# Performance work log

Hardware: AMD Instinct MI355X
Metric: run time of the kernel (lower is better)

The kernel has to match this reference:

```python
import jax, jax.numpy as jnp
from jax import lax
import numpy as np

D_MODEL = 1024
BATCH = 16
SEQ = 2048
DEPTH = 4
DEC_BATCH = 4
DEC_SEQ = 4096

GRID_W = 64
BRANCH_W = 256
N_BRANCH = 4
HEAD_DIM = 64
ATTN_SCALE = HEAD_DIM ** -0.5
NA_HEADS = BRANCH_W // HEAD_DIM
NA_KH = 8
NA_KW = 16
NA_QB = 16
NA_KSPAN = 32
HG_HEADS = 4
HG_DK = BRANCH_W // HG_HEADS
HG_CHUNK = 64
SG_GROUPS = 4
SG_CHUNK = 128
DIL_HEADS = BRANCH_W // HEAD_DIM
DIL_CONFIGS = ((128, 1), (512, 4), (2048, 16))
D_FF = -(-8 * D_MODEL // (3 * 256)) * 256
IN_SIZES = (3 * BRANCH_W,
            BRANCH_W, BRANCH_W, BRANCH_W, BRANCH_W, BRANCH_W,
            2 * BRANCH_W,
            3 * BRANCH_W)
IN_WIDTH = sum(IN_SIZES)
NEG = -1e30
EPS = 1e-6


def _rms_norm(x, g):
    xf = x.astype(jnp.float32)
    y = xf * lax.rsqrt(jnp.mean(xf * xf, axis=-1, keepdims=True) + EPS)
    return (y * g.astype(jnp.float32)).astype(x.dtype)


def _heads(t, n):
    return t.reshape(t.shape[0], t.shape[1], n, -1)


def _alibi_slopes(n):
    start = 2.0 ** (-8.0 / n)
    return np.array([start ** (h + 1) for h in range(n)], np.float32)


def _neighbourhood_attention(q, k, v, rpb):
    B, L, H, hd = q.shape
    rows = L // GRID_W
    kh = min(NA_KH, rows)
    ncb = GRID_W // NA_QB
    r = np.arange(rows)
    row_idx = np.clip(r - kh // 2, 0, rows - kh)[:, None] + np.arange(kh)[None, :]
    qcol = np.arange(GRID_W).reshape(ncb, NA_QB)
    col0 = np.clip(np.arange(ncb) * NA_QB - NA_KW // 2, 0, GRID_W - NA_KSPAN)
    col_idx = col0[:, None] + np.arange(NA_KSPAN)[None, :]
    win0 = np.clip(qcol - NA_KW // 2, 0, GRID_W - NA_KW)
    kc = col_idx[:, None, :]
    col_valid = (kc >= win0[..., None]) & (kc < win0[..., None] + NA_KW)
    row_off = row_idx - r[:, None] + NA_KH - 1
    col_off = np.clip(kc - qcol[..., None], -(NA_KW - 1), NA_KW - 1) + NA_KW - 1
    bias = rpb[:, row_off[:, None, None, :, None], col_off[None, :, :, None, :]]
    bias = jnp.where(col_valid[None, None, :, :, None, :], bias.astype(jnp.float32), NEG)
    qg = q.reshape(B, rows, ncb, NA_QB, H, hd)
    kg = k.reshape(B, rows, GRID_W, H, hd)[:, row_idx][:, :, :, col_idx]
    vg = v.reshape(B, rows, GRID_W, H, hd)[:, row_idx][:, :, :, col_idx]
    s = jnp.einsum('brnqhd,brknjhd->bhrnqkj', qg, kg, preferred_element_type=jnp.float32) * ATTN_SCALE + bias[None]
    p = jax.nn.softmax(s.reshape(B, H, rows, ncb, NA_QB, kh * NA_KSPAN), axis=-1).reshape(s.shape)
    o = jnp.einsum('bhrnqkj,brknjhd->brnqhd', p.astype(v.dtype), vg)
    return o.reshape(B, L, H, hd)


def _hgrn2_scan(q, k, logf, v):
    B, L, H, dk = q.shape
    dv = v.shape[-1]
    C = HG_CHUNK
    nc = L // C

    def chunks(t):
        return t.reshape(B, nc, C, H, t.shape[-1]).transpose(1, 0, 3, 2, 4)

    qc, kc, gc, vc = chunks(q), chunks(k), chunks(logf), chunks(v)
    A = jnp.cumsum(gc, axis=3)
    lower = np.tril(np.ones((C, C), bool))[:, :, None]

    def step(S, inp):
        qi, ki, ai, vi = inp
        diff = ai[:, :, :, None, :] - ai[:, :, None, :, :]
        decay = jnp.where(lower, jnp.exp(jnp.where(lower, diff, 0.0)), 0.0)
        att = jnp.einsum('bhti,bhtsi,bhsi->bhts', qi, decay, ki)
        o = jnp.einsum('bhts,bhsj->bhtj', att, vi) + jnp.einsum('bhti,bhij->bhtj', qi * jnp.exp(ai), S)
        a_last = ai[:, :, -1, :]
        k_dec = ki * jnp.exp(a_last[:, :, None, :] - ai)
        S = S * jnp.exp(a_last)[..., None] + jnp.einsum('bhsi,bhsj->bhij', k_dec, vi)
        return S, o

    S0 = jnp.zeros((B, H, dk, dv), jnp.float32)
    _, o = lax.scan(step, S0, (qc, kc, A, vc))
    return o.transpose(1, 0, 3, 2, 4).reshape(B, L, H, dv)


def _hgrn2_bidirectional(f_fwd, f_bwd, q_pre, i_pre, g_pre, lb, gnorm):
    B, L, _ = q_pre.shape
    f32 = jnp.float32
    q = jax.nn.silu(_heads(q_pre, HG_HEADS).astype(f32))
    v = _heads(i_pre, HG_HEADS).astype(f32)

    def gates(f_pre, lbd):
        x = _heads(f_pre, HG_HEADS).astype(f32)
        lbd = lbd.reshape(HG_HEADS, HG_DK)
        f = lbd + (1.0 - lbd) * jax.nn.sigmoid(x)
        kk = (1.0 - lbd) * jax.nn.sigmoid(-x)
        return kk, jnp.log(f)

    k_f, lf_f = gates(f_fwd, lb[0])
    k_b, lf_b = gates(f_bwd, lb[1])
    flip = lambda t: jnp.flip(t, axis=1)
    o = _hgrn2_scan(q, k_f, lf_f, v) + flip(_hgrn2_scan(flip(q), flip(k_b), flip(lf_b), flip(v)))
    o = o * lax.rsqrt(jnp.mean(o * o, axis=-1, keepdims=True) + EPS)
    return o.reshape(B, L, BRANCH_W) * gnorm.astype(f32) * jax.nn.silu(g_pre.astype(f32))


def _spatial_gating(uv, ln_g, ln_b, w_s, b_s):
    B, L, _ = uv.shape
    z = jax.nn.gelu(uv.astype(jnp.float32))
    u, v = jnp.split(z, 2, axis=-1)
    mu = jnp.mean(v, axis=-1, keepdims=True)
    var = jnp.mean(jnp.square(v - mu), axis=-1, keepdims=True)
    v = (v - mu) * lax.rsqrt(var + EPS) * ln_g.astype(jnp.float32) + ln_b.astype(jnp.float32)
    v = v.reshape(B, L // SG_CHUNK, SG_CHUNK, SG_GROUPS, BRANCH_W // SG_GROUPS)
    mixed = jnp.einsum('gts,bnsgc->bntgc', w_s.astype(jnp.float32), v) + b_s.astype(jnp.float32).T[:, :, None]
    return u * mixed.reshape(B, L, BRANCH_W)


def _dilated_group(q, k, v, half, dil, slopes):
    B, L, H, hd = q.shape
    n = L // dil
    blk = half // dil
    nb = -(-n // blk)
    n_pad = nb * blk

    def to_classes(t):
        return t.reshape(B, n, dil, H, hd).transpose(0, 2, 3, 1, 4)

    pad_q = ((0, 0), (0, 0), (0, 0), (0, n_pad - n), (0, 0))
    pad_k = ((0, 0), (0, 0), (0, 0), (blk, n_pad - n + blk), (0, 0))
    qc = jnp.pad(to_classes(q), pad_q).reshape(B, dil, H, nb, blk, hd)

    def key_windows(t):
        tb = jnp.pad(to_classes(t), pad_k).reshape(B, dil, H, nb + 2, blk, hd)
        return jnp.concatenate([tb[:, :, :, :-2], tb[:, :, :, 1:-1], tb[:, :, :, 2:]], axis=4)

    kw, vw = key_windows(k), key_windows(v)
    qi = np.arange(n_pad).reshape(nb, blk)
    ki = (np.arange(nb)[:, None] - 1) * blk + np.arange(3 * blk)[None, :]
    step = ki[:, None, :] - qi[:, :, None]
    valid = (np.abs(step) <= blk) & (ki[:, None, :] >= 0) & (ki[:, None, :] < n)
    dist = (np.abs(step) * dil).astype(np.float32)
    bias = jnp.where(valid[None], -slopes[:, None, None, None] * dist[None], NEG)
    s = jnp.einsum('bchnqd,bchnkd->bchnqk', qc, kw, preferred_element_type=jnp.float32) * ATTN_SCALE + bias[None, None]
    m = jnp.max(s, axis=-1)
    e = jnp.exp(s - m[..., None])
    den = jnp.sum(e, axis=-1)
    o = jnp.einsum('bchnqk,bchnkd->bchnqd', e, vw.astype(jnp.float32)) / den[..., None]

    def from_classes(t):
        t = t.reshape(B, dil, H, n_pad, *t.shape[5:])[:, :, :, :n]
        t = jnp.moveaxis(t, 3, 1)
        return t.reshape(B, L, H, *t.shape[4:])

    return from_classes(o), from_classes(m), from_classes(den)


def _dilated_attention(q, k, v):
    slopes = jnp.asarray(_alibi_slopes(DIL_HEADS))
    outs, maxes, dens = [], [], []
    for window, dil in DIL_CONFIGS:
        o, m, d = _dilated_group(q, k, v, window // 2, dil, slopes)
        outs.append(o); maxes.append(m); dens.append(d)
    ms = jnp.stack(maxes)
    wts = jnp.stack(dens) * jnp.exp(ms - jnp.max(ms, axis=0))
    wts = wts / jnp.sum(wts, axis=0)
    return jnp.einsum('gblh,gblhd->blhd', wts, jnp.stack(outs))


def _token_mixer(h, w_in, w_gate, b_gate, w_branch, w_o, na_rpb, lb, hg_gnorm, sg_ln_g, sg_ln_b, sg_w, sg_b):
    B, L, _ = h.shape
    proj = h @ w_in
    cuts = [int(i) for i in np.cumsum(IN_SIZES)[:-1]]
    na_qkv, hg_ff, hg_fb, hg_q, hg_i, hg_g, sg_uv, dl_qkv = jnp.split(proj, cuts, axis=-1)
    nq, nk, nv = jnp.split(na_qkv, 3, axis=-1)
    y_na = _neighbourhood_attention(_heads(nq, NA_HEADS), _heads(nk, NA_HEADS), _heads(nv, NA_HEADS), na_rpb)
    y_hg = _hgrn2_bidirectional(hg_ff, hg_fb, hg_q, hg_i, hg_g, lb, hg_gnorm)
    y_sg = _spatial_gating(sg_uv, sg_ln_g, sg_ln_b, sg_w, sg_b)
    dq, dk, dv = jnp.split(dl_qkv, 3, axis=-1)
    y_dl = _dilated_attention(_heads(dq, DIL_HEADS), _heads(dk, DIL_HEADS), _heads(dv, DIL_HEADS))
    branches = (y_na.reshape(B, L, BRANCH_W), y_hg, y_sg, y_dl.reshape(B, L, BRANCH_W))
    merged = jnp.zeros_like(h)
    for bi in range(N_BRANCH):
        gate = jax.nn.sigmoid(h @ w_gate[bi] + b_gate[bi])
        merged = merged + gate * (branches[bi].astype(h.dtype) @ w_branch[bi])
    return merged @ w_o


def _swiglu(h, wg, wu, wd):
    return (jax.nn.silu(h @ wg) * (h @ wu)) @ wd


def _trunk(x, c, w_ada, b_ada, g_norm_mix, g_norm_ffn, w_in, w_gate, b_gate, w_branch, w_o,
           na_rpb, hg_lb, hg_gnorm, sg_ln_g, sg_ln_b, sg_w, sg_b, w_ffn_gate, w_ffn_up, w_ffn_down, g_final):
    lb_soft = jax.nn.softmax(hg_lb.astype(jnp.float32), axis=1)
    lower_bounds = jnp.cumsum(lb_soft, axis=1) - lb_soft[:, :1]
    cs = jax.nn.silu(c)
    for l in range(DEPTH):
        mod = cs @ w_ada[l] + b_ada[l]
        sh1, sc1, g1, sh2, sc2, g2 = [m[:, None, :] for m in jnp.split(mod, 6, axis=-1)]
        h = _rms_norm(x, g_norm_mix[l]) * (1 + sc1) + sh1
        y = _token_mixer(h, w_in[l], w_gate[l], b_gate[l], w_branch[l], w_o[l], na_rpb[l], lower_bounds[:, l],
                         hg_gnorm[l], sg_ln_g[l], sg_ln_b[l], sg_w[l], sg_b[l])
        x = x + (g1 * y).astype(x.dtype)
        h = _rms_norm(x, g_norm_ffn[l]) * (1 + sc2) + sh2
        x = x + (g2 * _swiglu(h, w_ffn_gate[l], w_ffn_up[l], w_ffn_down[l])).astype(x.dtype)
    return _rms_norm(x, g_final)


def setup_inputs(seed: int = 0) -> dict:
    key = jax.random.key(seed)
    ks = jax.random.split(key, 32)
    nrm = lambda i, shape, s: jax.random.normal(ks[i], shape, jnp.float32) * s
    D = D_MODEL
    return {
        "x_prompt": nrm(0, (BATCH, SEQ, D), 1.0),
        "x_sample": nrm(1, (DEC_BATCH, DEC_SEQ, D), 1.0),
        "c_prompt": nrm(2, (BATCH, D), 1.0),
        "c_sample": nrm(3, (DEC_BATCH, D), 1.0),
        "w_ada": nrm(4, (DEPTH, D, 6 * D), 0.5 * D ** -0.5),
        "b_ada": nrm(5, (DEPTH, 6 * D), 0.01),
        "g_norm_mix": 1.0 + nrm(6, (DEPTH, D), 0.1),
        "g_norm_ffn": 1.0 + nrm(7, (DEPTH, D), 0.1),
        "w_in": nrm(8, (DEPTH, D, IN_WIDTH), D ** -0.5),
        "w_gate": nrm(9, (DEPTH, N_BRANCH, D, D), D ** -0.5),
        "b_gate": nrm(10, (DEPTH, N_BRANCH, D), 0.01),
        "w_branch": nrm(11, (DEPTH, N_BRANCH, BRANCH_W, D), BRANCH_W ** -0.5),
# ... rest of the reference not shown
```

## Files before the change

kernel.hip:

```cpp
#include <hip/hip_runtime.h>
#include <hip/hip_cooperative_groups.h>
#include <cstdio>
#include <cstdint>
namespace cg = cooperative_groups;

#define LAS __attribute__((address_space(3)))
typedef unsigned short bf16_t;
typedef short bf16x8 __attribute__((ext_vector_type(8)));
typedef float f32x4 __attribute__((ext_vector_type(4)));
typedef unsigned u32x4 __attribute__((ext_vector_type(4)));
typedef unsigned u32x2 __attribute__((ext_vector_type(2)));

constexpr int DM = 1024, TC = 16384, NCHUNK = 3, NIN = 3328, DFF = 2816, NLAYER = 4, NB = 20;
constexpr int P_NAQ = 0, P_NAK = 256, P_NAV = 512, P_FF = 768, P_FB = 1024, P_HQ = 1280, P_HI = 1536, P_HGATE = 1792, P_SU = 2048, P_SV = 2304, P_DQ = 2560, P_DK = 2816, P_DV = 3072;
constexpr float EPSV = 1e-6f;
constexpr int LDS_BYTES = 147456;
constexpr int NTHR = 512;

constexpr size_t OFF_CTL = 0;
constexpr size_t OFF_MOD = 16384;
constexpr size_t SZ_MOD = (size_t)NB * NLAYER * 6144 * 4;
constexpr size_t OFF_MODP = OFF_MOD + SZ_MOD;
constexpr size_t OFF_WIN = OFF_MODP + 8 * SZ_MOD;
constexpr size_t OFF_WG = OFF_WIN + (size_t)NLAYER * NIN * DM * 2;
// ... 363 lines not shown
#pragma unroll
        for (int j = 0; j < 4; ++j) { v[j] = xr[64 * j]; s += (v[j][0] * v[j][0] + v[j][1] * v[j][1]) + (v[j][2] * v[j][2] + v[j][3] * v[j][3]); }
        const float rstd = rsqrtf(wave_sum(s) * (1.f / DM) + EPSV);
        if (copy_to) { f32x4* cr = (f32x4*)(copy_to + (size_t)row * DM) + lane;
#pragma unroll
            for (int j = 0; j < 4; ++j) cr[64 * j] = v[j]; }
        const f32x4* gr = (const f32x4*)g + lane;
        const f32x4* shr = (const f32x4*)(mod_sh + (size_t)b * (NLAYER * 6144)) + lane;
        const f32x4* scr = (const f32x4*)(mod_sc + (size_t)b * (NLAYER * 6144)) + lane;
        u32x2* o = (u32x2*)(H + (size_t)row * DM) + lane;
#pragma unroll
        for (int j = 0; j < 4; ++j) { const f32x4 gg = gr[64 * j], sh = shr[64 * j], sc = scr[64 * j];
            const f32x4 y = v[j] * rstd * gg * (sc + 1.f) + sh;
            u32x2 w; w.x = pk2(y[0], y[1]); w.y = pk2(y[2], y[3]); o[64 * j] = w; }
    }
}
__device__ __forceinline__ void phase_final_norm(float* X, const float* g) {
    const int tid = opaque_tid(), lane = tid & 63, gw = blockIdx.x * 8 + (tid >> 6), NGW = gridDim.x * 8;
    for (int row = gw; row < TC; row += NGW) {
        f32x4* xr = (f32x4*)(X + (size_t)row * DM) + lane;
        f32x4 v[4]; float s = 0.f;
#pragma unroll
        for (int j = 0; j < 4; ++j) { v[j] = xr[64 * j]; s += (v[j][0] * v[j][0] + v[j][1] * v[j][1]) + (v[j][2] * v[j][2] + v[j][3] * v[j][3]); }
        const float rstd = rsqrtf(wave_sum(s) * (1.f / DM) + EPSV);
        const f32x4* gr = (const f32x4*)g + lane;
#pragma unroll
        for (int j = 0; j < 4; ++j) xr[64 * j] = v[j] * rstd * gr[64 * j];
    }
}

struct AttnState { f32x4 o[4]; float m, l; };
constexpr int VT_LD = 40;
constexpr int VT_BYTES = 64 * VT_LD * 2;
template <class TokOfKey>
__device__ __forceinline__ void attn_stage_v(LAS bf16_t* vt, const bf16_t* P, int vcol, int lane, const TokOfKey& tok_of_key) {
#pragma unroll
    for (int i = 0; i < 4; ++i) { const int pc = lane + 64 * i, key = pc >> 3, ch = pc & 7;
        const u32x4 v = *(const u32x4*)(P + (size_t)tok_of_key(key) * NIN + vcol + 8 * ch);
        const int slot = 8 * ((key & 15) >> 2) + 4 * (key >> 4) + (key & 3);
        LAS bf16_t* d = vt + ch * VT_LD + slot;
        d[0 * 8 * VT_LD] = (bf16_t)(v.x & 0xffffu); d[1 * 8 * VT_LD] = (bf16_t)(v.x >> 16);
        d[2 * 8 * VT_LD] = (bf16_t)(v.y & 0xffffu); d[3 * 8 * VT_LD] = (bf16_t)(v.y >> 16);
        d[4 * 8 * VT_LD] = (bf16_t)(v.z & 0xffffu); d[5 * 8 * VT_LD] = (bf16_t)(v.z >> 16);
        d[6 * 8 * VT_LD] = (bf16_t)(v.w & 0xffffu); d[7 * 8 * VT_LD] = (bf16_t)(v.w >> 16); }
}
__device__ __forceinline__ void attn_update(AttnState& st, const float (&s)[2][4], const bool (&valid)[2][4], LAS bf16_t* vt, int fr, int fq) {
    float mx = fmaxf(fmaxf(fmaxf(s[0][0], s[0][1]), fmaxf(s[0][2], s[0][3])), fmaxf(fmaxf(s[1][0], s[1][1]), fmaxf(s[1][2], s[1][3])));
    mx = fmaxf(mx, __shfl_xor(mx, 16)); mx = fmaxf(mx, __shfl_xor(mx, 32));
    const float mn = fmaxf(st.m, mx), alpha = __expf(st.m - mn);
    float pv[2][4]; float ps = 0.f;
#pragma unroll
    for (int t = 0; t < 2; ++t)
#pragma unroll
        for (int r = 0; r < 4; ++r) { pv[t][r] = valid[t][r] ? __expf(s[t][r] - mn) : 0.f; ps += pv[t][r]; }
    st.m = mn; st.l = st.l * alpha + ps;
    union { bf16x8 v; unsigned u[4]; } pf;
    pf.u[0] = pk2(pv[0][0], pv[0][1]); pf.u[1] = pk2(pv[0][2], pv[0][3]); pf.u[2] = pk2(pv[1][0], pv[1][1]); pf.u[3] = pk2(pv[1][2], pv[1][3]);
    __builtin_amdgcn_wave_barrier();
#pragma unroll
    for (int dt = 0; dt < 4; ++dt) {
        const bf16x8 vf = *(const LAS bf16x8*)(vt + ((fr & 7) * 8 + 2 * dt + (fr >> 3)) * VT_LD + 8 * fq);
        st.o[dt] = st.o[dt] * alpha;
        st.o[dt] = MFMA16(vf, pf.v, st.o[dt]);
    }
    __builtin_amdgcn_wave_barrier();
}

__device__ __forceinline__ void na_item(int item, const bf16_t* P, bf16_t* BR, const float* rpb  , int L, LAS unsigned char* lds) {
    const int tid = opaque_tid(), lane = tid & 63, wave = tid >> 6, fr = lane & 15, fq = lane >> 4;
    const int rr = item >> 1, h = (item & 1) * 2 + (wave >> 2), n = wave & 3;
    const int rows = L >> 6, seq = rr / rows, r = rr % rows, seqbase = seq * L;
    const int r0 = min(max(r - 4, 0), rows - 8);
    LAS bf16_t* vt = (LAS bf16_t*)(lds + wave * VT_BYTES);
    const int qtok = seqbase + r * 64 + 16 * n + fr;
    bf16x8 qf[2];
#pragma unroll
    for (int ks = 0; ks < 2; ++ks) qf[ks] = *(const bf16x8*)(P + (size_t)qtok * NIN + P_NAQ + 64 * h + 32 * ks + 8 * fq);
    const int col0 = min(max(16 * n - 8, 0), 32), qcol = 16 * n + fr, win0 = min(max(qcol - 8, 0), 48);
    AttnState st;
#pragma unroll
    for (int dt = 0; dt < 4; ++dt) st.o[dt] = (f32x4){0.f, 0.f, 0.f, 0.f};
    st.m = -1e30f; st.l = 0.f;
    const float* rp = rpb + h * (15 * 31);
    for (int kr = 0; kr < 8; ++kr) {
        const int krow = r0 + kr, rowtok = seqbase + krow * 64 + col0;
        attn_stage_v(vt, P, P_NAV + 64 * h, lane, [&](int key) { return rowtok + key; });
        f32x4 sacc[2];
#pragma unroll
        for (int t = 0; t < 2; ++t) { sacc[t] = (f32x4){0.f, 0.f, 0.f, 0.f};
#pragma unroll
            for (int ks = 0; ks < 2; ++ks) { const bf16x8 kf = *(const bf16x8*)(P + (size_t)(rowtok + 16 * t + fr) * NIN + P_NAK + 64 * h + 32 * ks + 8 * fq);
                sacc[t] = MFMA16(kf, qf[ks], sacc[t]); } }
        const float* rrow = rp + (krow - r + 7) * 31;
        float s[2][4]; bool valid[2][4];
#pragma unroll
        for (int t = 0; t < 2; ++t)
#pragma unroll
            for (int g = 0; g < 4; ++g) { const int kc = col0 + 16 * t + 4 * fq + g; const bool v = (kc >= win0) && (kc < win0 + 16);
                const int ci = min(max(kc - qcol + 15, 0), 30);
                valid[t][g] = v; s[t][g] = v ? sacc[t][g] * 0.125f + rrow[ci] : -1e30f; }
        attn_update(st, s, valid, vt, fr, fq);
    }
    float l = st.l; l += __shfl_xor(l, 16); l += __shfl_xor(l, 32);
    const float inv = 1.f / l;
    bf16_t* orow = BR + (size_t)qtok * DM + 0 + 64 * h + 4 * fq;
#pragma unroll
    for (int dt = 0; dt < 4; ++dt) { u32x2 o; o.x = pk2(st.o[dt][0] * inv, st.o[dt][1] * inv); o.y = pk2(st.o[dt][2] * inv, st.o[dt][3] * inv); *(u32x2*)(orow + 16 * dt) = o; }
}

constexpr int DL_OLD = 68;
constexpr int DL_O_OFF = 8 * VT_BYTES;
constexpr int DL_M_OFF = DL_O_OFF + 256 * DL_OLD * 4;
constexpr int DL_L_OFF = DL_M_OFF + 1024;
__device__ __forceinline__ void dl_item(int item, const bf16_t* P, bf16_t* BR, int L, LAS unsigned char* lds) {
    const int tid = opaque_tid(), lane = tid & 63, wave = tid >> 6, fr = lane & 15, fq = lane >> 4;
    const int sp = item >> 2, h = item & 3;
    const int t0 = sp * 256, seq = t0 / L, seqbase = seq * L, p0 = t0 - seqbase;
    LAS bf16_t* vt = (LAS bf16_t*)(lds + wave * VT_BYTES);
    LAS float* OL = (LAS float*)(lds + DL_O_OFF); LAS float* ML = (LAS float*)(lds + DL_M_OFF); LAS float* LL = (LAS float*)(lds + DL_L_OFF);
    __syncthreads();
    for (int e = tid; e < 256 * DL_OLD; e += NTHR) OL[e] = 0.f;
    if (tid < 256) { ML[tid] = -1e30f; LL[tid] = 0.f; }
    __syncthreads();
    const float slope = (h == 0) ? 0.25f : (h == 1) ? 0.0625f : (h == 2) ? 0.015625f : 0.00390625f;
    for (int cfg = 0; cfg < 3; ++cfg) {
        const int dsh = 2 * cfg, dil = 1 << dsh, n = L >> dsh;
        for (int qi = 0; qi < 2; ++qi) {
            const int qt = 2 * wave + qi;
            const int r = (cfg == 0) ? 0 : (cfg == 1) ? (qt >> 2) : qt;
            const int sub = (cfg == 0) ? qt : (cfg == 1) ? (qt & 3) : 0;
            const int j0 = (p0 >> dsh) + 16 * sub, qj = j0 + fr;
            const int qtok = seqbase + (qj << dsh) + r;
            bf16x8 qf[2];
#pragma unroll
            for (int ks = 0; ks < 2; ++ks) qf[ks] = *(const bf16x8*)(P + (size_t)qtok * NIN + P_DQ + 64 * h + 32 * ks + 8 * fq);
            AttnState st;
#pragma unroll
            for (int dt = 0; dt < 4; ++dt) st.o[dt] = (f32x4){0.f, 0.f, 0.f, 0.f};
            st.m = -1e30f; st.l = 0.f;
            for (int sx = 0; sx < 5; ++sx) {
                const int kb = j0 - 64 + 32 * sx;
                if (kb + 32 <= 0 || kb >= n) continue;
                attn_stage_v(vt, P, P_DV + 64 * h, lane, [&](int key) { const int kj = min(max(kb + key, 0), n - 1); return seqbase + (kj << dsh) + r; });
                f32x4 sacc[2];
#pragma unroll
                for (int t = 0; t < 2; ++t) { sacc[t] = (f32x4){0.f, 0.f, 0.f, 0.f};
                    const int kj = min(max(kb + 16 * t + fr, 0), n - 1); const int ktok = seqbase + (kj << dsh) + r;
#pragma unroll
                    for (int ks = 0; ks < 2; ++ks) { const bf16x8 kf = *(const bf16x8*)(P + (size_t)ktok * NIN + P_DK + 64 * h + 32 * ks + 8 * fq);
                        sacc[t] = MFMA16(kf, qf[ks], sacc[t]); } }
                float s[2][4]; bool valid[2][4];
#pragma unroll
                for (int t = 0; t < 2; ++t)
#pragma unroll
                    for (int g = 0; g < 4; ++g) { const int kj = kb + 16 * t + 4 * fq + g; const int dist = abs(kj - qj);
                        const bool v = (dist <= 64) && (kj >= 0) && (kj < n);
                        valid[t][g] = v; s[t][g] = v ? sacc[t][g] * 0.125f - slope * (float)(dist << dsh) : -1e30f; }
                attn_update(st, s, valid, vt, fr, fq);
            }
            float l = st.l; l += __shfl_xor(l, 16); l += __shfl_xor(l, 32);
            const int ql = ((16 * sub + fr) << dsh) + r;
            const float mo = ML[ql], lo = LL[ql], mn = fmaxf(mo, st.m), a = __expf(mo - mn), b = __expf(st.m - mn);
            LAS float* orow = OL + ql * DL_OLD + 4 * fq;
#pragma unroll
            for (int dt = 0; dt < 4; ++dt) { f32x4 ov = *(LAS f32x4*)(orow + 16 * dt); ov = ov * a + st.o[dt] * b; *(LAS f32x4*)(orow + 16 * dt) = ov; }
            __builtin_amdgcn_wave_barrier();
            if (fq == 0) { ML[ql] = mn; LL[ql] = lo * a + l * b; }
        }
        __syncthreads();
    }
    for (int e = tid; e < 256 * 8; e += NTHR) { const int ql = e >> 3, c8 = e & 7;
        const float inv = 1.f / LL[ql]; const LAS float* orow = OL + ql * DL_OLD + 8 * c8;
        const f32x4 a = *(const LAS f32x4*)orow, b = *(const LAS f32x4*)(orow + 4);
        u32x4 o; o.x = pk2(a[0] * inv, a[1] * inv); o.y = pk2(a[2] * inv, a[3] * inv); o.z = pk2(b[0] * inv, b[1] * inv); o.w = pk2(b[2] * inv, b[3] * inv);
        *(u32x4*)(BR + (size_t)(t0 + ql) * DM + 768 + 64 * h + 8 * c8) = o; }
}

constexpr int SG_WLD = 136, SG_VLD = 136;
constexpr int SG_V_OFF = 128 * SG_WLD * 2;
__device__ __forceinline__ void sg_item(int item, const bf16_t* P, bf16_t* BR, const bf16_t* sgw  , const float* ln_g, const float* ln_b, const float* sgb  , LAS unsigned char* lds) {
    const int tid = opaque_tid(), lane = tid & 63, wave = tid >> 6, fr = lane & 15, fq = lane >> 4;
    const int nc = item >> 2, g = item & 3, t0 = nc * 128;
    LAS bf16_t* WL = (LAS bf16_t*)lds; LAS bf16_t* VT = (LAS bf16_t*)(lds + SG_V_OFF);
    __syncthreads();
    for (int e = tid; e < 128 * 16; e += NTHR) { const int row = e >> 4, c8 = e & 15;
        *(LAS u32x4*)(WL + row * SG_WLD + 8 * c8) = *(const u32x4*)(sgw + ((size_t)g * 128 + row) * 128 + 8 * c8); }
    {
        const int s = tid >> 2, qd = tid & 3;
        const bf16_t* vp = P + (size_t)(t0 + s) * NIN + P_SV + 64 * qd;
        float sum = 0.f, sq = 0.f;
#pragma unroll
// ... 9 lines not shown
            const unsigned ww[4] = {w.x, w.y, w.z, w.w};
#pragma unroll
            for (int j = 0; j < 4; ++j) {
                const int c = 16 * qd + 8 * i + 2 * j, ch = 64 * g + c;
                const float a = (gelu_tanh(bflo(ww[j])) - mean) * rstd * ln_g[ch] + ln_b[ch], b = (gelu_tanh(bfhi(ww[j])) - mean) * rstd * ln_g[ch + 1] + ln_b[ch + 1];
                VT[c * SG_VLD + s] = f2bf(a); VT[(c + 1) * SG_VLD + s] = f2bf(b); } }
    }
    __syncthreads();
    f32x4 acc[4];
#pragma unroll
    for (int ni = 0; ni < 4; ++ni) acc[ni] = (f32x4){0.f, 0.f, 0.f, 0.f};
#pragma unroll
    for (int ks = 0; ks < 4; ++ks) { const bf16x8 a = *(const LAS bf16x8*)(WL + (16 * wave + fr) * SG_WLD + 32 * ks + 8 * fq);
#pragma unroll
        for (int ni = 0; ni < 4; ++ni) { const bf16x8 b = *(const LAS bf16x8*)(VT + (16 * ni + fr) * SG_VLD + 32 * ks + 8 * fq); acc[ni] = MFMA16(a, b, acc[ni]); } }
#pragma unroll
    for (int reg = 0; reg < 4; ++reg) { const int t = 16 * wave + 4 * fq + reg; const float bs = sgb[g * 128 + t];
        const bf16_t* up = P + (size_t)(t0 + t) * NIN + P_SU + 64 * g; bf16_t* op = BR + (size_t)(t0 + t) * DM + 512 + 64 * g;
#pragma unroll
        for (int ni = 0; ni < 4; ++ni) { const int c = 16 * ni + fr; const float u = gelu_tanh(bf2f(up[c])); op[c] = f2bf(u * (acc[ni][reg] + bs)); } }
}

constexpr int HG_LF_OFF = 0;
constexpr int HG_T_OFF = 32768;
constexpr int HG_TLD = 72, HG_TB = 64 * HG_TLD * 2;
__device__ __forceinline__ float hg_lb(const float* hg_lb_in, int dir, int l, int ch) {
    const float* q = hg_lb_in + (size_t)dir * NLAYER * 256 + ch;
    const float a0 = q[0], a1 = q[256], a2 = q[512], a3 = q[768];
    const float mx = fmaxf(fmaxf(a0, a1), fmaxf(a2, a3));
    const float e0 = __expf(a0 - mx), e1 = __expf(a1 - mx), e2 = __expf(a2 - mx), e3 = __expf(a3 - mx);
    const float num = (l >= 1 ? e1 : 0.f) + (l >= 2 ? e2 : 0.f) + (l >= 3 ? e3 : 0.f);
    return num / (e0 + e1 + e2 + e3);
}
__device__ __forceinline__ void hg_front(const bf16_t* P, int t0, int h, int l, const float* hg_lb_in, LAS unsigned char* lds) {
    const int tid = opaque_tid();
    LAS float* LF = (LAS float*)(lds + HG_LF_OFF);
    {
        const int s = tid >> 3, i0 = 8 * (tid & 7);
#pragma unroll
        for (int dir = 0; dir < 2; ++dir) {
            const u32x4 w = *(const u32x4*)(P + (size_t)(t0 + s) * NIN + (dir ? P_FB : P_FF) + 64 * h + i0);
            const unsigned ww[4] = {w.x, w.y, w.z, w.w};
#pragma unroll
            for (int j = 0; j < 4; ++j) {
                const float lb0 = hg_lb(hg_lb_in, dir, l, 64 * h + i0 + 2 * j), lb1 = hg_lb(hg_lb_in, dir, l, 64 * h + i0 + 2 * j + 1);
                const float f0 = lb0 + (1.f - lb0) * sigmoidf_(bflo(ww[j])), f1 = lb1 + (1.f - lb1) * sigmoidf_(bfhi(ww[j]));
                LF[dir * 4096 + s * 64 + i0 + 2 * j] = __logf(f0); LF[dir * 4096 + s * 64 + i0 + 2 * j + 1] = __logf(f1); }
        }
    }
    __syncthreads();
    if (tid < 128) { const int dir = tid >> 6, i = tid & 63; LAS float* a = LF + dir * 4096 + i; float run = 0.f;
        if (dir == 0) { for (int s = 0; s < 64; ++s) { run += a[s * 64]; a[s * 64] = run; } }
        else { for (int s = 63; s >= 0; --s) { run += a[s * 64]; a[s * 64] = run; } } }
    __syncthreads();
}
__device__ __forceinline__ float hg_kk(const float* hg_lb_in, int dir, int l, int ch, float x) { const float lb = hg_lb(hg_lb_in, dir, l, ch); return (1.f - lb) * sigmoidf_(-x); }

__device__ __forceinline__ void hgA_item(int item, const bf16_t* P, float* HGST, float* HGD, int l, const float* hg_lb_in, LAS unsigned char* lds) {
    const int tid = opaque_tid(), lane = tid & 63, wave = tid >> 6, fr = lane & 15, fq = lane >> 4;
    const int cc = item >> 2, h = item & 3, t0 = cc * 64;
    __syncthreads();
    hg_front(P, t0, h, l, hg_lb_in, lds);
    LAS float* LF = (LAS float*)(lds + HG_LF_OFF);
    LAS bf16_t* KD0 = (LAS bf16_t*)(lds + HG_T_OFF); LAS bf16_t* KD1 = (LAS bf16_t*)(lds + HG_T_OFF + HG_TB); LAS bf16_t* VT = (LAS bf16_t*)(lds + HG_T_OFF + 2 * HG_TB);
    {
        const int s = tid >> 3, i0 = 8 * (tid & 7);
#pragma unroll
        for (int dir = 0; dir < 2; ++dir) {
            const u32x4 w = *(const u32x4*)(P + (size_t)(t0 + s) * NIN + (dir ? P_FB : P_FF) + 64 * h + i0);
            const unsigned ww[4] = {w.x, w.y, w.z, w.w};
            LAS bf16_t* KD = dir ? KD1 : KD0; const LAS float* A = LF + dir * 4096; const int slast = dir ? 0 : 63;
#pragma unroll
            for (int j = 0; j < 8; ++j) { const int i = i0 + j; const float x = (j & 1) ? bfhi(ww[j >> 1]) : bflo(ww[j >> 1]);
                const float kd = hg_kk(hg_lb_in, dir, l, 64 * h + i, x) * __expf(A[slast * 64 + i] - A[s * 64 + i]);
                KD[i * HG_TLD + s] = f2bf(kd); }
        }
        const u32x4 w = *(const u32x4*)(P + (size_t)(t0 + s) * NIN + P_HI + 64 * h + i0);
        const unsigned ww[4] = {w.x, w.y, w.z, w.w};
#pragma unroll
        for (int j = 0; j < 8; ++j) VT[(i0 + j) * HG_TLD + s] = (bf16_t)((j & 1) ? (ww[j >> 1] >> 16) : (ww[j >> 1] & 0xffffu));
        if (tid < 128) { const int dir = tid >> 6, i = tid & 63; HGD[((size_t)(cc * 4 + h) * 2 + dir) * 64 + i] = __expf(LF[dir * 4096 + (dir ? 0 : 63) * 64 + i]); }
    }
    __syncthreads();
    {
        const int dir = wave >> 2, mt = wave & 3; const LAS bf16_t* KD = dir ? KD1 : KD0;
        f32x4 acc[4];
#pragma unroll
        for (int ni = 0; ni < 4; ++ni) acc[ni] = (f32x4){0.f, 0.f, 0.f, 0.f};
#pragma unroll
        for (int ks = 0; ks < 2; ++ks) { const bf16x8 a = *(const LAS bf16x8*)(VT + (16 * mt + fr) * HG_TLD + 32 * ks + 8 * fq);
#pragma unroll
            for (int ni = 0; ni < 4; ++ni) { const bf16x8 b = *(const LAS bf16x8*)(KD + (16 * ni + fr) * HG_TLD + 32 * ks + 8 * fq); acc[ni] = MFMA16(a, b, acc[ni]); } }
        float* dst = HGST + ((size_t)(cc * 4 + h) * 2 + dir) * 4096;
#pragma unroll
        for (int ni = 0; ni < 4; ++ni)
#pragma unroll
            for (int reg = 0; reg < 4; ++reg) dst[(16 * mt + 4 * fq + reg) * 64 + 16 * ni + fr] = acc[ni][reg];
    }
}
__device__ __forceinline__ void hgB_phase(float* HGST, const float* HGD, int L) {
    const int ncs = L >> 6, nseq = TC / L, total = nseq * 8 * 4096;
    for (int e = blockIdx.x * NTHR + opaque_tid(); e < total; e += gridDim.x * NTHR) {
        const int ji = e & 4095, dir = (e >> 12) & 1, h = (e >> 13) & 3, seq = e >> 15, i = ji & 63;
        float S = 0.f;
        for (int c = 0; c < ncs; ++c) { const int cc = seq * ncs + (dir ? (ncs - 1 - c) : c);
            const size_t o = ((size_t)(cc * 4 + h) * 2 + dir);
            const float u = HGST[o * 4096 + ji], d = HGD[o * 64 + i];
            HGST[o * 4096 + ji] = S; S = S * d + u; }
    }
}
__device__ __forceinline__ void hgC_item(int item, const bf16_t* P, bf16_t* BR, const float* HGST, int l, const float* hg_lb_in, const float* gnorm  , LAS unsigned char* lds) {
    const int tid = opaque_tid(), lane = tid & 63, wave = tid >> 6, fr = lane & 15, fq = lane >> 4;
    const int cc = item >> 2, h = item & 3, t0 = cc * 64;
    __syncthreads();
    hg_front(P, t0, h, l, hg_lb_in, lds);
    LAS float* LF = (LAS float*)(lds + HG_LF_OFF);
#define HGT(k) ((LAS bf16_t*)(lds + HG_T_OFF + (k) * HG_TB))
    {
        const int s = tid >> 3, i0 = 8 * (tid & 7);
        const u32x4 wq = *(const u32x4*)(P + (size_t)(t0 + s) * NIN + P_HQ + 64 * h + i0);
        const unsigned wqq[4] = {wq.x, wq.y, wq.z, wq.w};
#pragma unroll
        for (int dir = 0; dir < 2; ++dir) {
            const u32x4 w = *(const u32x4*)(P + (size_t)(t0 + s) * NIN + (dir ? P_FB : P_FF) + 64 * h + i0);
            const unsigned ww[4] = {w.x, w.y, w.z, w.w};
            const LAS float* A = LF + dir * 4096;
            u32x4 oq, ok, oe; unsigned* oqp = (unsigned*)&oq; unsigned* okp = (unsigned*)&ok; unsigned* oep = (unsigned*)&oe;
#pragma unroll
            for (int j2 = 0; j2 < 4; ++j2) { float qt[2], kt[2], qe[2];
#pragma unroll
                for (int e = 0; e < 2; ++e) { const int i = i0 + 2 * j2 + e; const float x = e ? bfhi(ww[j2]) : bflo(ww[j2]); const float qs = siluf_(e ? bfhi(wqq[j2]) : bflo(wqq[j2]));
                    const float a = A[s * 64 + i], ref = A[32 * 64 + i];
                    const float d1 = fminf(fmaxf(a - ref, -80.f), 80.f);
                    qt[e] = qs * __expf(d1); kt[e] = hg_kk(hg_lb_in, dir, l, 64 * h + i, x) * __expf(-d1); qe[e] = qs * __expf(a); }
                oqp[j2] = pk2(qt[0], qt[1]); okp[j2] = pk2(kt[0], kt[1]); oep[j2] = pk2(qe[0], qe[1]); }
            *(LAS u32x4*)(HGT(0 + dir) + s * HG_TLD + i0) = oq; *(LAS u32x4*)(HGT(2 + dir) + s * HG_TLD + i0) = ok; *(LAS u32x4*)(HGT(4 + dir) + s * HG_TLD + i0) = oe;
        }
        const u32x4 w = *(const u32x4*)(P + (size_t)(t0 + s) * NIN + P_HI + 64 * h + i0);
        const unsigned ww[4] = {w.x, w.y, w.z, w.w};
        LAS bf16_t* VT = HGT(6);
#pragma unroll
        for (int j = 0; j < 8; ++j) VT[(i0 + j) * HG_TLD + s] = (bf16_t)((j & 1) ? (ww[j >> 1] >> 16) : (ww[j >> 1] & 0xffffu));
        { const int dir = tid >> 8, j = (tid >> 2) & 63, i4 = 16 * (tid & 3);
          const float* src = HGST + ((size_t)(cc * 4 + h) * 2 + dir) * 4096 + j * 64 + i4; LAS bf16_t* dstp = HGT(8 + dir) + j * HG_TLD + i4;
#pragma unroll
          for (int q = 0; q < 2; ++q) { const f32x4 a = *(const f32x4*)(src + 8 * q), b = *(const f32x4*)(src + 8 * q + 4);
              u32x4 o; o.x = pk2(a[0], a[1]); o.y = pk2(a[2], a[3]); o.z = pk2(b[0], b[1]); o.w = pk2(b[2], b[3]); *(LAS u32x4*)(dstp + 8 * q) = o; } }
    }
    __syncthreads();
    {
        const int mt = wave >> 1;
#pragma unroll
        for (int q = 0; q < 2; ++q) { const int nt = 2 * (wave & 1) + q;
            f32x4 af = (f32x4){0.f, 0.f, 0.f, 0.f}, ab = (f32x4){0.f, 0.f, 0.f, 0.f};
            if (nt <= mt) {
#pragma unroll
                for (int ks = 0; ks < 2; ++ks) af = MFMA16(*(const LAS bf16x8*)(HGT(0) + (16 * mt + fr) * HG_TLD + 32 * ks + 8 * fq), *(const LAS bf16x8*)(HGT(2) + (16 * nt + fr) * HG_TLD + 32 * ks + 8 * fq), af); }
            if (nt >= mt) {
#pragma unroll
                for (int ks = 0; ks < 2; ++ks) ab = MFMA16(*(const LAS bf16x8*)(HGT(1) + (16 * mt + fr) * HG_TLD + 32 * ks + 8 * fq), *(const LAS bf16x8*)(HGT(3) + (16 * nt + fr) * HG_TLD + 32 * ks + 8 * fq), ab); }
            const int s = 16 * nt + fr;
#pragma unroll
            for (int reg = 0; reg < 4; ++reg) { const int t = 16 * mt + 4 * fq + reg;
                const float v = ((s <= t) ? af[reg] : 0.f) + ((s >= t) ? ab[reg] : 0.f);
                HGT(7)[t * HG_TLD + s] = f2bf(v); } }
    }
    __syncthreads();
// ... 52 lines not shown
    }
    nloc = mine > 0u ? mine : 1u; nx = cnt > 0u ? cnt : 1u;
}
__device__ __forceinline__ void xcd_barrier(const XcdBarrier& b) {
    asm volatile("s_waitcnt vmcnt(0)" ::: "memory");
    __syncthreads();
    if (threadIdx.x == 0) {
        unsigned* bar = b.bar;
        __builtin_amdgcn_s_waitcnt(0);
        unsigned nloc = b.st[0], nx = b.st[1];
        if (nloc == 0u) { xcd_barrier_complete(bar, b.x, nloc, nx); b.st[0] = nloc; b.st[1] = nx; }
        const unsigned old = xb_add(&bar[XB_XSUB(b.x)], 1u);
        const unsigned gen = old / nloc;
        if (old + 1u == (gen + 1u) * nloc) {
            __builtin_amdgcn_fence(__ATOMIC_RELEASE, "agent");
            asm volatile("s_waitcnt vmcnt(0)" ::: "memory");
            const unsigned og = xb_add(&bar[XB_TOP], 1u);
            const unsigned tg = og / nx;
            if (og + 1u == (tg + 1u) * nx) xb_add(&bar[XB_TOPGEN], 1u);
            else XB_SPIN(xb_ld(&bar[XB_TOPGEN]) == tg, bar);
            __builtin_amdgcn_fence(__ATOMIC_ACQUIRE, "agent");
            xb_add(&bar[XB_XGEN(b.x)], 1u);
            asm volatile("s_waitcnt vmcnt(0)" ::: "memory");
        } else {
            XB_SPIN(xb_ld(&bar[XB_XGEN(b.x)]) == gen, bar);
            __builtin_amdgcn_fence(__ATOMIC_ACQUIRE, "agent");
            asm volatile("s_waitcnt vmcnt(0)" ::: "memory");
        }
    }
    __syncthreads();
}

#define GRID_SYNC() xcd_barrier(xbar)

__global__ void __launch_bounds__(512, 2) fwd_megakernel(Params p) {
    extern __shared__ __attribute__((aligned(16))) unsigned char smem[];
    LAS unsigned char* lds = (LAS unsigned char*)smem;
    cg::grid_group grid = cg::this_grid();
    unsigned char* ws = p.ws;
    const int G = gridDim.x, c = blockIdx.x;
    float* MOD = (float*)(ws + OFF_MOD);
    bf16_t* H = (bf16_t*)(ws + OFF_H); bf16_t* P = (bf16_t*)(ws + OFF_P); bf16_t* BR = (bf16_t*)(ws + OFF_BR); bf16_t* MG = (bf16_t*)(ws + OFF_MG);
    bf16_t* ACT = P;
    float* HGST = (float*)(ws + OFF_HGST); float* HGD = (float*)(ws + OFF_HGD);

    volatile LAS unsigned* xst = (volatile LAS unsigned*)(lds + LDS_BYTES - 16);
    if (threadIdx.x == 0) { xst[0] = 0u; xst[1] = 0u; }
    __syncthreads();
    const XcdBarrier xbar = xcd_barrier_post((unsigned*)(ws + OFF_CTL), xst);
#ifndef SKIP_PRO
    phase_prologue(p, lds);
#endif
    grid.sync();
    phase_mod_reduce(p);
    GRID_SYNC();

    for (int ck = 0; ck < NCHUNK; ++ck) {
        const int L = chunk_L(ck), bbase = chunk_bbase(ck);
        float* X = p.out + (size_t)ck * TC * DM;
        const float* xin = (ck < 2) ? p.in[0] + (size_t)ck * TC * DM : p.in[1];
        for (int l = 0; l < NLAYER; ++l) {
            const float* modl = MOD + (size_t)l * 6144;
            phase_norm_mod(l == 0 ? xin : X, l == 0 ? X : nullptr, H, p.in[6] + l * DM, modl + 0, modl + 1024, L, bbase);
            GRID_SYNC();
#ifndef SKIP_G1
            { SchedStd S; S.to.init(TC / 256, NIN / 256, G, c); S.A = (const char*)H; S.B = (const char*)(ws + OFF_WIN) + (size_t)l * NIN * DM * 2; S.atile = 256 * DM * 2; S.btile = 256 * DM * 2; S.nt = DM / 64;
              EpiProj E; E.O = P; E.ldc = NIN;
              pg8::gemm_phase(lds, DM, DM, S, E); }
            #endif
            GRID_SYNC();
#ifndef SKIP_MIX1
            for (int it = c; it < 256 + 1024; it += G) {
                if (it < 256) dl_item(it, P, BR, L, lds);
                else hgA_item(it - 256, P, HGST, HGD, l, p.in[14], lds);
            }
            #endif
            GRID_SYNC();
#ifndef SKIP_MIX2
            hgB_phase(HGST, HGD, L);
            for (int it = c; it < 512 + 512; it += G) {
                if (it < 512) { __syncthreads(); na_item(it, P, BR, p.in[13] + (size_t)l * 4 * 15 * 31, L, lds); }
                else sg_item(it - 512, P, BR, (const bf16_t*)(ws + OFF_SGW) + (size_t)l * 4 * 128 * 128, p.in[16] + l * 256, p.in[17] + l * 256, p.in[19] + l * 512, lds);
            }
            #endif
            GRID_SYNC();
#ifndef SKIP_MIX3
            for (int it = c; it < 1024; it += G) hgC_item(it, P, BR, HGST, l, p.in[14], p.in[15] + l * 256, lds);
            #endif
            GRID_SYNC();
#ifndef SKIP_MERGE
            { SchedMerge S; S.to.init(TC / 256, DM / 256, G, c); S.H = (const char*)H; S.BR = (const char*)BR; S.WG = (const char*)(ws + OFF_WG) + (size_t)l * 4 * DM * DM * 2; S.WB = (const char*)(ws + OFF_WB) + (size_t)l * DM * DM * 2;
              EpiMerge E; E.MG = MG; E.bgate = p.in[10] + (size_t)l * 4 * DM; E.scr = (unsigned char*)P + (size_t)c * MERGE_SCR_PER_BLOCK;
              pg8::gemm_phase(lds, DM, DM, S, E); }
            #endif
            GRID_SYNC();
#ifndef SKIP_WO
            { SchedStd S; S.to.init(TC / 256, DM / 256, G, c); S.A = (const char*)MG; S.B = (const char*)(ws + OFF_WO) + (size_t)l * DM * DM * 2; S.atile = 256 * DM * 2; S.btile = 256 * DM * 2; S.nt = DM / 64;
              EpiRes E; E.X = X; E.gm = modl + 2048; E.L = L; E.bbase = bbase;
              pg8::gemm_phase(lds, DM, DM, S, E); }
            #endif
            GRID_SYNC();
            phase_norm_mod(X, nullptr, H, p.in[7] + l * DM, modl + 3072, modl + 4096, L, bbase);
            GRID_SYNC();
#ifndef SKIP_F1
            { SchedStd S; S.to.init(TC / 256, 2 * DFF / 256, G, c); S.A = (const char*)H; S.B = (const char*)(ws + OFF_WGU) + (size_t)l * 2 * DFF * DM * 2; S.atile = 256 * DM * 2; S.btile = 256 * DM * 2; S.nt = DM / 64;
              EpiAct E; E.O = ACT;
              pg8::gemm_phase(lds, DM, DM, S, E); }
            #endif
            GRID_SYNC();
#ifndef SKIP_F2
            { SchedStd S; S.to.init(TC / 256, DM / 256, G, c); S.A = (const char*)ACT; S.B = (const char*)(ws + OFF_WD) + (size_t)l * DM * DFF * 2; S.atile = (size_t)256 * DFF * 2; S.btile = (size_t)256 * DFF * 2; S.nt = DFF / 64;
              EpiRes E; E.X = X; E.gm = modl + 5120; E.L = L; E.bbase = bbase;
              pg8::gemm_phase(lds, DFF, DFF, S, E); }
            #endif
            GRID_SYNC();
        }
        phase_final_norm(X, p.in[23]);
    }
}

extern "C" void kernel_launch(void* const* d_in, const int* in_sizes, int n_in, void* d_out, int out_size, void* d_ws, size_t ws_size, hipStream_t stream) {
    static int grid = 0;
// ... 22 lines not shown
```

Measured before the change: 13.58 ms.

## Prefetch next K/V tiles in attention loops and parallelize HGRN prefix scans

Measured after the change: 12.41 ms. -8.7%, faster.

```diff
diff --git a/kernel.hip b/kernel.hip
--- a/kernel.hip
+++ b/kernel.hip
@@ -419,11 +419,18 @@
 struct AttnState { f32x4 o[4]; float m, l; };
 constexpr int VT_LD = 40;
 constexpr int VT_BYTES = 64 * VT_LD * 2;
-template <class TokOfKey>
-__device__ __forceinline__ void attn_stage_v(LAS bf16_t* vt, const bf16_t* P, int vcol, int lane, const TokOfKey& tok_of_key) {
+struct KVRegs { bf16x8 k[2][2]; u32x4 v[4]; };
+template <class TokK, class TokV>
+__device__ __forceinline__ void kv_load(KVRegs& kv, const bf16_t* P, int kcol, int vcol, int lane, int fq, const TokK& tok_k, const TokV& tok_v) {
+#pragma unroll
+    for (int t = 0; t < 2; ++t) { const bf16_t* kp = P + (size_t)tok_k(t) * NIN + kcol + 8 * fq; kv.k[t][0] = *(const bf16x8*)kp; kv.k[t][1] = *(const bf16x8*)(kp + 32); }
+#pragma unroll
+    for (int i = 0; i < 4; ++i) { const int pc = lane + 64 * i, key = pc >> 3, ch = pc & 7; kv.v[i] = *(const u32x4*)(P + (size_t)tok_v(key) * NIN + vcol + 8 * ch); }
+}
+__device__ __forceinline__ void attn_stage_v(LAS bf16_t* vt, const KVRegs& kv, int lane) {
 #pragma unroll
     for (int i = 0; i < 4; ++i) { const int pc = lane + 64 * i, key = pc >> 3, ch = pc & 7;
-        const u32x4 v = *(const u32x4*)(P + (size_t)tok_of_key(key) * NIN + vcol + 8 * ch);
+        const u32x4 v = kv.v[i];
         const int slot = 8 * ((key & 15) >> 2) + 4 * (key >> 4) + (key & 3);
         LAS bf16_t* d = vt + ch * VT_LD + slot;
         d[0 * 8 * VT_LD] = (bf16_t)(v.x & 0xffffu); d[1 * 8 * VT_LD] = (bf16_t)(v.x >> 16);
@@ -469,24 +476,34 @@
     for (int dt = 0; dt < 4; ++dt) st.o[dt] = (f32x4){0.f, 0.f, 0.f, 0.f};
     st.m = -1e30f; st.l = 0.f;
     const float* rp = rpb + h * (15 * 31);
+    KVRegs cur;
+    { const int rowtok = seqbase + r0 * 64 + col0; kv_load(cur, P, P_NAK + 64 * h, P_NAV + 64 * h, lane, fq, [&](int t) { return rowtok + 16 * t + fr; }, [&](int key) { return rowtok + key; }); }
+#pragma unroll 2
     for (int kr = 0; kr < 8; ++kr) {
-        const int krow = r0 + kr, rowtok = seqbase + krow * 64 + col0;
-        attn_stage_v(vt, P, P_NAV + 64 * h, lane, [&](int key) { return rowtok + key; });
+        const int krow = r0 + kr;
+        KVRegs nxt;
+        { const int rowtok = seqbase + min(krow + 1, r0 + 7) * 64 + col0;
+          kv_load(nxt, P, P_NAK + 64 * h, P_NAV + 64 * h, lane, fq, [&](int t) { return rowtok + 16 * t + fr; }, [&](int key) { return rowtok + key; }); }
+        const float* rrow = rp + (krow - r + 7) * 31;
+        float bias[2][4]; bool valid[2][4];
+#pragma unroll
+        for (int t = 0; t < 2; ++t)
+#pragma unroll
+            for (int g = 0; g < 4; ++g) { const int kc = col0 + 16 * t + 4 * fq + g; valid[t][g] = (kc >= win0) && (kc < win0 + 16);
+                bias[t][g] = rrow[min(max(kc - qcol + 15, 0), 30)]; }
+        attn_stage_v(vt, cur, lane);
         f32x4 sacc[2];
 #pragma unroll
         for (int t = 0; t < 2; ++t) { sacc[t] = (f32x4){0.f, 0.f, 0.f, 0.f};
 #pragma unroll
-            for (int ks = 0; ks < 2; ++ks) { const bf16x8 kf = *(const bf16x8*)(P + (size_t)(rowtok + 16 * t + fr) * NIN + P_NAK + 64 * h + 32 * ks + 8 * fq);
-                sacc[t] = MFMA16(kf, qf[ks], sacc[t]); } }
-        const float* rrow = rp + (krow - r + 7) * 31;
-        float s[2][4]; bool valid[2][4];
+            for (int ks = 0; ks < 2; ++ks) sacc[t] = MFMA16(cur.k[t][ks], qf[ks], sacc[t]); }
+        float s[2][4];
 #pragma unroll
         for (int t = 0; t < 2; ++t)
 #pragma unroll
-            for (int g = 0; g < 4; ++g) { const int kc = col0 + 16 * t + 4 * fq + g; const bool v = (kc >= win0) && (kc < win0 + 16);
-                const int ci = min(max(kc - qcol + 15, 0), 30);
-                valid[t][g] = v; s[t][g] = v ? sacc[t][g] * 0.125f + rrow[ci] : -1e30f; }
+            for (int g = 0; g < 4; ++g) s[t][g] = valid[t][g] ? sacc[t][g] * 0.125f + bias[t][g] : -1e30f;
         attn_update(st, s, valid, vt, fr, fq);
+        cur = nxt;
     }
     float l = st.l; l += __shfl_xor(l, 16); l += __shfl_xor(l, 32);
     const float inv = 1.f / l;
@@ -525,17 +542,25 @@
 #pragma unroll
             for (int dt = 0; dt < 4; ++dt) st.o[dt] = (f32x4){0.f, 0.f, 0.f, 0.f};
             st.m = -1e30f; st.l = 0.f;
-            for (int sx = 0; sx < 5; ++sx) {
+            int s_lo = 0, s_hi = 5;
+            while (s_lo < 5 && j0 - 64 + 32 * s_lo + 32 <= 0) ++s_lo;
+            while (s_hi > s_lo && j0 - 64 + 32 * (s_hi - 1) >= n) --s_hi;
+            KVRegs cur;
+            { const int kb = j0 - 64 + 32 * s_lo;
+              kv_load(cur, P, P_DK + 64 * h, P_DV + 64 * h, lane, fq, [&](int t) { const int kj = min(max(kb + 16 * t + fr, 0), n - 1); return seqbase + (kj << dsh) + r; },
+                      [&](int key) { const int kj = min(max(kb + key, 0), n - 1); return seqbase + (kj << dsh) + r; }); }
+            for (int sx = s_lo; sx < s_hi; ++sx) {
                 const int kb = j0 - 64 + 32 * sx;
-                if (kb + 32 <= 0 || kb >= n) continue;
-                attn_stage_v(vt, P, P_DV + 64 * h, lane, [&](int key) { const int kj = min(max(kb + key, 0), n - 1); return seqbase + (kj << dsh) + r; });
+                KVRegs nxt;
+                { const int kb2 = j0 - 64 + 32 * min(sx + 1, s_hi - 1);
+                  kv_load(nxt, P, P_DK + 64 * h, P_DV + 64 * h, lane, fq, [&](int t) { const int kj = min(max(kb2 + 16 * t + fr, 0), n - 1); return seqbase + (kj << dsh) + r; },
+                          [&](int key) { const int kj = min(max(kb2 + key, 0), n - 1); return seqbase + (kj << dsh) + r; }); }
+                attn_stage_v(vt, cur, lane);
                 f32x4 sacc[2];
 #pragma unroll
                 for (int t = 0; t < 2; ++t) { sacc[t] = (f32x4){0.f, 0.f, 0.f, 0.f};
-                    const int kj = min(max(kb + 16 * t + fr, 0), n - 1); const int ktok = seqbase + (kj << dsh) + r;
-#pragma unroll
-                    for (int ks = 0; ks < 2; ++ks) { const bf16x8 kf = *(const bf16x8*)(P + (size_t)ktok * NIN + P_DK + 64 * h + 32 * ks + 8 * fq);
-                        sacc[t] = MFMA16(kf, qf[ks], sacc[t]); } }
+#pragma unroll
+                    for (int ks = 0; ks < 2; ++ks) sacc[t] = MFMA16(cur.k[t][ks], qf[ks], sacc[t]); }
                 float s[2][4]; bool valid[2][4];
 #pragma unroll
                 for (int t = 0; t < 2; ++t)
@@ -544,6 +569,7 @@
                         const bool v = (dist <= 64) && (kj >= 0) && (kj < n);
                         valid[t][g] = v; s[t][g] = v ? sacc[t][g] * 0.125f - slope * (float)(dist << dsh) : -1e30f; }
                 attn_update(st, s, valid, vt, fr, fq);
+                cur = nxt;
             }
             float l = st.l; l += __shfl_xor(l, 16); l += __shfl_xor(l, 32);
             const int ql = ((16 * sub + fr) << dsh) + r;
@@ -619,9 +645,13 @@
     const float num = (l >= 1 ? e1 : 0.f) + (l >= 2 ? e2 : 0.f) + (l >= 3 ? e3 : 0.f);
     return num / (e0 + e1 + e2 + e3);
 }
+constexpr int HG_TOT_OFF = HG_T_OFF + 10 * HG_TB;
+constexpr int HG_LB_OFF = HG_TOT_OFF + 2048;
 __device__ __forceinline__ void hg_front(const bf16_t* P, int t0, int h, int l, const float* hg_lb_in, LAS unsigned char* lds) {
     const int tid = opaque_tid();
-    LAS float* LF = (LAS float*)(lds + HG_LF_OFF);
+    LAS float* LF = (LAS float*)(lds + HG_LF_OFF); LAS float* TOT = (LAS float*)(lds + HG_TOT_OFF); LAS float* LBS = (LAS float*)(lds + HG_LB_OFF);
+    if (tid < 128) LBS[tid] = hg_lb(hg_lb_in, tid >> 6, l, 64 * h + (tid & 63));
+    __syncthreads();
     {
         const int s = tid >> 3, i0 = 8 * (tid & 7);
 #pragma unroll
@@ -630,18 +660,29 @@
             const unsigned ww[4] = {w.x, w.y, w.z, w.w};
 #pragma unroll
             for (int j = 0; j < 4; ++j) {
-                const float lb0 = hg_lb(hg_lb_in, dir, l, 64 * h + i0 + 2 * j), lb1 = hg_lb(hg_lb_in, dir, l, 64 * h + i0 + 2 * j + 1);
+                const float lb0 = LBS[dir * 64 + i0 + 2 * j], lb1 = LBS[dir * 64 + i0 + 2 * j + 1];
                 const float f0 = lb0 + (1.f - lb0) * sigmoidf_(bflo(ww[j])), f1 = lb1 + (1.f - lb1) * sigmoidf_(bfhi(ww[j]));
                 LF[dir * 4096 + s * 64 + i0 + 2 * j] = __logf(f0); LF[dir * 4096 + s * 64 + i0 + 2 * j + 1] = __logf(f1); }
         }
     }
     __syncthreads();
-    if (tid < 128) { const int dir = tid >> 6, i = tid & 63; LAS float* a = LF + dir * 4096 + i; float run = 0.f;
-        if (dir == 0) { for (int s = 0; s < 64; ++s) { run += a[s * 64]; a[s * 64] = run; } }
-        else { for (int s = 63; s >= 0; --s) { run += a[s * 64]; a[s * 64] = run; } } }
-    __syncthreads();
-}
-__device__ __forceinline__ float hg_kk(const float* hg_lb_in, int dir, int l, int ch, float x) { const float lb = hg_lb(hg_lb_in, dir, l, ch); return (1.f - lb) * sigmoidf_(-x); }
+    {
+        const int dir = tid >> 8, seg = (tid >> 6) & 3, i = tid & 63;
+        LAS float* a = LF + dir * 4096 + i;
+        float r[16]; float run = 0.f;
+#pragma unroll
+        for (int k = 0; k < 16; ++k) { const int sidx = dir ? (16 * seg + 15 - k) : (16 * seg + k); run += a[sidx * 64]; r[k] = run; }
+        TOT[(dir * 4 + seg) * 64 + i] = run;
+        __syncthreads();
+        float off = 0.f;
+#pragma unroll
+        for (int q = 0; q < 4; ++q) { const float tq = TOT[(dir * 4 + q) * 64 + i]; off += (dir ? (q > seg) : (q < seg)) ? tq : 0.f; }
+#pragma unroll
+        for (int k = 0; k < 16; ++k) { const int sidx = dir ? (16 * seg + 15 - k) : (16 * seg + k); a[sidx * 64] = r[k] + off; }
+    }
+    __syncthreads();
+}
+__device__ __forceinline__ float hg_kk(LAS unsigned char* lds, int dir, int i, float x) { const float lb = ((LAS float*)(lds + HG_LB_OFF))[dir * 64 + i]; return (1.f - lb) * sigmoidf_(-x); }
 
 __device__ __forceinline__ void hgA_item(int item, const bf16_t* P, float* HGST, float* HGD, int l, const float* hg_lb_in, LAS unsigned char* lds) {
     const int tid = opaque_tid(), lane = tid & 63, wave = tid >> 6, fr = lane & 15, fq = lane >> 4;
@@ -659,7 +700,7 @@
             LAS bf16_t* KD = dir ? KD1 : KD0; const LAS float* A = LF + dir * 4096; const int slast = dir ? 0 : 63;
 #pragma unroll
             for (int j = 0; j < 8; ++j) { const int i = i0 + j; const float x = (j & 1) ? bfhi(ww[j >> 1]) : bflo(ww[j >> 1]);
-                const float kd = hg_kk(hg_lb_in, dir, l, 64 * h + i, x) * __expf(A[slast * 64 + i] - A[s * 64 + i]);
+                const float kd = hg_kk(lds, dir, i, x) * __expf(A[slast * 64 + i] - A[s * 64 + i]);
                 KD[i * HG_TLD + s] = f2bf(kd); }
         }
         const u32x4 w = *(const u32x4*)(P + (size_t)(t0 + s) * NIN + P_HI + 64 * h + i0);
@@ -690,10 +731,15 @@
     for (int e = blockIdx.x * NTHR + opaque_tid(); e < total; e += gridDim.x * NTHR) {
         const int ji = e & 4095, dir = (e >> 12) & 1, h = (e >> 13) & 3, seq = e >> 15, i = ji & 63;
         float S = 0.f;
-        for (int c = 0; c < ncs; ++c) { const int cc = seq * ncs + (dir ? (ncs - 1 - c) : c);
-            const size_t o = ((size_t)(cc * 4 + h) * 2 + dir);
-            const float u = HGST[o * 4096 + ji], d = HGD[o * 64 + i];
-            HGST[o * 4096 + ji] = S; S = S * d + u; }
+        for (int c0 = 0; c0 < ncs; c0 += 8) {
+            float u[8], d[8];
+#pragma unroll
+            for (int k = 0; k < 8; ++k) { const int cc = seq * ncs + (dir ? (ncs - 1 - (c0 + k)) : (c0 + k)); const size_t o = ((size_t)(cc * 4 + h) * 2 + dir);
+                u[k] = HGST[o * 4096 + ji]; d[k] = HGD[o * 64 + i]; }
+#pragma unroll
+            for (int k = 0; k < 8; ++k) { const int cc = seq * ncs + (dir ? (ncs - 1 - (c0 + k)) : (c0 + k)); const size_t o = ((size_t)(cc * 4 + h) * 2 + dir);
+                HGST[o * 4096 + ji] = S; S = S * d[k] + u[k]; }
+        }
     }
 }
 __device__ __forceinline__ void hgC_item(int item, const bf16_t* P, bf16_t* BR, const float* HGST, int l, const float* hg_lb_in, const float* gnorm  , LAS unsigned char* lds) {
@@ -719,7 +765,7 @@
                 for (int e = 0; e < 2; ++e) { const int i = i0 + 2 * j2 + e; const float x = e ? bfhi(ww[j2]) : bflo(ww[j2]); const float qs = siluf_(e ? bfhi(wqq[j2]) : bflo(wqq[j2]));
                     const float a = A[s * 64 + i], ref = A[32 * 64 + i];
                     const float d1 = fminf(fmaxf(a - ref, -80.f), 80.f);
-                    qt[e] = qs * __expf(d1); kt[e] = hg_kk(hg_lb_in, dir, l, 64 * h + i, x) * __expf(-d1); qe[e] = qs * __expf(a); }
+                    qt[e] = qs * __expf(d1); kt[e] = hg_kk(lds, dir, i, x) * __expf(-d1); qe[e] = qs * __expf(a); }
                 oqp[j2] = pk2(qt[0], qt[1]); okp[j2] = pk2(kt[0], kt[1]); oep[j2] = pk2(qe[0], qe[1]); }
             *(LAS u32x4*)(HGT(0 + dir) + s * HG_TLD + i0) = oq; *(LAS u32x4*)(HGT(2 + dir) + s * HG_TLD + i0) = ok; *(LAS u32x4*)(HGT(4 + dir) + s * HG_TLD + i0) = oe;
         }
@@ -838,6 +884,9 @@
 }
 
 #define GRID_SYNC() xcd_barrier(xbar)
+#ifndef MIXREP
+#define MIXREP 1
+#endif
 
 __global__ void __launch_bounds__(512, 2) fwd_megakernel(Params p) {
     extern __shared__ __attribute__((aligned(16))) unsigned char smem[];
@@ -875,6 +924,7 @@
               pg8::gemm_phase(lds, DM, DM, S, E); }
             #endif
             GRID_SYNC();
+            for (int rep = 0; rep < MIXREP; ++rep) {
 #ifndef SKIP_MIX1
             for (int it = c; it < 256 + 1024; it += G) {
                 if (it < 256) dl_item(it, P, BR, L, lds);
@@ -894,6 +944,7 @@
             for (int it = c; it < 1024; it += G) hgC_item(it, P, BR, HGST, l, p.in[14], p.in[15] + l * 256, lds);
             #endif
             GRID_SYNC();
+            }
 #ifndef SKIP_MERGE
             { SchedMerge S; S.to.init(TC / 256, DM / 256, G, c); S.H = (const char*)H; S.BR = (const char*)BR; S.WG = (const char*)(ws + OFF_WG) + (size_t)l * 4 * DM * DM * 2; S.WB = (const char*)(ws + OFF_WB) + (size_t)l * DM * DM * 2;
               EpiMerge E; E.MG = MG; E.bgate = p.in[10] + (size_t)l * 4 * DM; E.scr = (unsigned char*)P + (size_t)c * MERGE_SCR_PER_BLOCK;
```
